# Kernel optimization log

Hardware: AMD Instinct MI355X
Metric: run time of the kernel (lower is better)

The kernel has to match this reference:

```python
"""Two layers of a hybrid parallel-branch backbone for a flow-matching generator over latent tokens.

Inputs:
  x      (BATCH, SEQ, D_MODEL)    noisy latent tokens (flattened grid, row = t // GRID_W, col = t % GRID_W)
  c      (BATCH, D_MODEL)         per-sample conditioning vector (timestep + pooled condition)
  ctx    (BATCH, CTX_LEN, D_MODEL) context tokens, an un-noised prefix processed by the same layers
  c_ctx  (D_MODEL,)               learned constant conditioning vector for context tokens
  per-layer weights stacked over DEPTH.
Output:
  (BATCH, SEQ, D_MODEL) latent stream after DEPTH layers.

Each layer: sandwich RMSNorm with adaLN shift/scale/gate, one combined input projection feeding two
parallel token mixers (windowed GQA with sink logits, differential attention), each widened with a SiLU
gate path, projected to D_MODEL, merged by per-channel sigmoid gates, then one output projection.
"""
import math
import jax, jax.numpy as jnp
from jax import lax
import numpy as np

D_MODEL = 2048
BATCH = 2
SEQ = 8192
DEPTH = 2

GRID_W = 64
CTX_LEN = 256
HEAD_DIM = 128
A_Q_HEADS = D_MODEL // HEAD_DIM
A_KV_HEADS = A_Q_HEADS // 4
A_GROUP = A_Q_HEADS // A_KV_HEADS
WINDOW = 128
BLOCK = 128
B_QK_DIM = HEAD_DIM
B_V_DIM = 2 * B_QK_DIM
B_HEADS = D_MODEL // B_V_DIM
A_WIDTH = A_Q_HEADS * HEAD_DIM
A_KV_WIDTH = A_KV_HEADS * HEAD_DIM
B_QK_WIDTH = B_HEADS * 2 * B_QK_DIM
B_WIDTH = B_HEADS * B_V_DIM
KV_SPLITS = (A_KV_WIDTH, A_KV_WIDTH, B_QK_WIDTH, B_WIDTH)
Q_SPLITS = (A_WIDTH, A_WIDTH, B_QK_WIDTH, B_WIDTH, D_MODEL, D_MODEL)
KV_COLS = sum(KV_SPLITS)
Q_COLS = sum(Q_SPLITS)
IN_COLS = KV_COLS + Q_COLS
ROPE_THETA = 10000.0
EPS = 1e-6
NEG = -1e30
ADA_STD = 0.5


def rmsnorm(x, g):
    xf = x.astype(jnp.float32)
    y = xf * lax.rsqrt(jnp.mean(xf * xf, axis=-1, keepdims=True) + EPS)
    return (y * g.astype(jnp.float32)).astype(x.dtype)


def split_cols(p, sizes):
    idx = np.cumsum(sizes)[:-1].tolist()
    return jnp.split(p, idx, axis=-1)


def axial_rope_tables(n_lat):
    rows = n_lat // GRID_W
    r = jnp.repeat(jnp.arange(rows, dtype=jnp.float32), GRID_W)
    col = jnp.tile(jnp.arange(GRID_W, dtype=jnp.float32), rows)
    n_freq = HEAD_DIM // 4
    inv = ROPE_THETA ** (-jnp.arange(n_freq, dtype=jnp.float32) / n_freq)
    ang = jnp.concatenate([r[:, None] * inv, col[:, None] * inv], axis=-1)
    return jnp.cos(ang), jnp.sin(ang)


def apply_rope(x, cos, sin):
    half = x.shape[-1] // 2
    x1, x2 = x[..., :half], x[..., half:]
    c = cos[None, :, None, :].astype(x.dtype)
    s = sin[None, :, None, :].astype(x.dtype)
    return jnp.concatenate([x1 * c - x2 * s, x2 * c + x1 * s], axis=-1)


def adaln(cvec, w, b):
    m = jax.nn.silu(cvec) @ w + b
    return jnp.split(m, 3, axis=-1)


def window_gqa_latent(q, k, v, k_ctx, v_ctx, sink):
    B, S = q.shape[0], q.shape[1]
    C = k_ctx.shape[1]
    nb = S // BLOCK
    scale = HEAD_DIM ** -0.5
    qb = q.reshape(B, nb, BLOCK, A_KV_HEADS, A_GROUP, HEAD_DIM) * scale
    pad = ((0, 0), (BLOCK, BLOCK), (0, 0), (0, 0))
    kb = jnp.pad(k, pad).reshape(B, nb + 2, BLOCK, A_KV_HEADS, HEAD_DIM)
    vb = jnp.pad(v, pad).reshape(B, nb + 2, BLOCK, A_KV_HEADS, HEAD_DIM)
    kw = jnp.concatenate([kb[:, :-2], kb[:, 1:-1], kb[:, 2:]], axis=2)
    vw = jnp.concatenate([vb[:, :-2], vb[:, 1:-1], vb[:, 2:]], axis=2)
    s_loc = jnp.einsum('bnqhgd,bnkhd->bnhgqk', qb, kw).astype(jnp.float32)
    blk = jnp.arange(nb)[:, None, None]
    qpos = blk * BLOCK + jnp.arange(BLOCK)[None, :, None]
    kpos = (blk - 1) * BLOCK + jnp.arange(3 * BLOCK)[None, None, :]
    valid = (kpos >= 0) & (kpos < S) & (jnp.abs(qpos - kpos) <= WINDOW)
    s_loc = jnp.where(valid[None, :, None, None], s_loc, NEG)
    s_ctx = jnp.einsum('bnqhgd,bchd->bnhgqc', qb, k_ctx).astype(jnp.float32)
    s_sink = jnp.broadcast_to(sink.astype(jnp.float32).reshape(1, 1, A_KV_HEADS, A_GROUP, 1, 1),
                              s_ctx.shape[:-1] + (1,))
    p = jax.nn.softmax(jnp.concatenate([s_loc, s_ctx, s_sink], axis=-1), axis=-1)
    p_loc = p[..., :3 * BLOCK].astype(v.dtype)
    p_ctx = p[..., 3 * BLOCK:3 * BLOCK + C].astype(v.dtype)
    o = (jnp.einsum('bnhgqk,bnkhd->bnqhgd', p_loc, vw)
         + jnp.einsum('bnhgqc,bchd->bnqhgd', p_ctx, v_ctx))
    return o.reshape(B, S, A_WIDTH)


def window_gqa_context(q, k, v, sink):
    B, C = q.shape[0], q.shape[1]
    qg = q.reshape(B, C, A_KV_HEADS, A_GROUP, HEAD_DIM) * (HEAD_DIM ** -0.5)
    s = jnp.einsum('bqhgd,bkhd->bhgqk', qg, k).astype(jnp.float32)
    s_sink = jnp.broadcast_to(sink.astype(jnp.float32).reshape(1, A_KV_HEADS, A_GROUP, 1, 1),
                              s.shape[:-1] + (1,))
    p = jax.nn.softmax(jnp.concatenate([s, s_sink], axis=-1), axis=-1)[..., :C].astype(v.dtype)
    o = jnp.einsum('bhgqk,bkhd->bqhgd', p, v)
    return o.reshape(B, C, A_WIDTH)


def diff_attn_latent(q, k_all, v_all, lam):
    B, S = q.shape[0], q.shape[1]
    nb = S // BLOCK
    qb = jnp.moveaxis(q.reshape(B, nb, BLOCK, B_HEADS, 2, B_QK_DIM) * (B_QK_DIM ** -0.5), 1, 0)

    def one_block(qblk):
        s = jnp.einsum('bqhmd,bkhmd->bhmqk', qblk, k_all).astype(jnp.float32)
        p = jax.nn.softmax(s, axis=-1)
        pd = (p[:, :, 0] - lam * p[:, :, 1]).astype(v_all.dtype)
        return jnp.einsum('bhqk,bkhe->bqhe', pd, v_all)

    o = lax.map(one_block, qb)
    return jnp.moveaxis(o, 0, 1).reshape(B, S, B_HEADS, B_V_DIM)


def diff_attn_context(q, k, v, lam):
    s = jnp.einsum('bqhmd,bkhmd->bhmqk', q * (B_QK_DIM ** -0.5), k).astype(jnp.float32)
    p = jax.nn.softmax(s, axis=-1)
    pd = (p[:, :, 0] - lam * p[:, :, 1]).astype(v.dtype)
    return jnp.einsum('bhqk,bkhe->bqhe', pd, v)


def diff_output(o, g_sub, lam_init):
    B, L = o.shape[0], o.shape[1]
    return (rmsnorm(o, g_sub) * (1.0 - lam_init)).reshape(B, L, B_WIDTH)


def branch_merge(o_a, z_a, o_b, z_b, g_a, g_b, wpa, wpb, wo):
    y_a = (o_a * jax.nn.silu(z_a)) @ wpa
    y_b = (o_b * jax.nn.silu(z_b)) @ wpb
    return (jax.nn.sigmoid(g_a) * y_a + jax.nn.sigmoid(g_b) * y_b) @ wo


def setup_inputs(seed: int = 0) -> dict:
    key = jax.random.key(seed)
    ks = jax.random.split(key, 16)
    f32 = jnp.float32
    D = D_MODEL
    nrm = lambda k, shape, s: jax.random.normal(k, shape, f32) * s
    return {
        "x": nrm(ks[0], (BATCH, SEQ, D), 1.0),
        "c": nrm(ks[1], (BATCH, D), 1.0),
        "ctx": nrm(ks[2], (BATCH, CTX_LEN, D), 1.0),
        "c_ctx": nrm(ks[3], (D,), 1.0),
        "w_ada": nrm(ks[4], (DEPTH, D, 3 * D), ADA_STD * D ** -0.5),
        "b_ada": nrm(ks[5], (DEPTH, 3 * D), 0.01),
        "g_pre": 1.0 + nrm(ks[6], (DEPTH, D), 0.02),
        "g_post": 1.0 + nrm(ks[7], (DEPTH, D), 0.02),
        "w_in": nrm(ks[8], (DEPTH, D, IN_COLS), D ** -0.5),
        "sink": nrm(ks[9], (DEPTH, A_Q_HEADS), 1.0),
        "lam_qk": nrm(ks[10], (DEPTH, 4, B_QK_DIM), 0.1),
        "g_subln": 1.0 + nrm(ks[11], (DEPTH, B_V_DIM), 0.02),
        "w_proj_a": nrm(ks[12], (DEPTH, A_WIDTH, D), A_WIDTH ** -0.5),
        "w_proj_b": nrm(ks[13], (DEPTH, B_WIDTH, D), B_WIDTH ** -0.5),
        "w_out": nrm(ks[14], (DEPTH, D, D), D ** -0.5),
    }


def reference(x, c, ctx, c_ctx, w_ada, b_ada, g_pre, g_post, w_in, sink, lam_qk, g_subln,
              w_proj_a, w_proj_b, w_out):
    B, S = x.shape[0], x.shape[1]
    C = ctx.shape[1]
    cos, sin = axial_rope_tables(S)
    for l in range(DEPTH):
        last = l == DEPTH - 1
        lam_init = 0.8 - 0.6 * math.exp(-0.3 * l)
        lq1, lk1, lq2, lk2 = [t.astype(jnp.float32) for t in lam_qk[l]]
        lam = jnp.exp(jnp.sum(lq1 * lk1)) - jnp.exp(jnp.sum(lq2 * lk2)) + lam_init

        sh_x, sc_x, gt_x = adaln(c, w_ada[l], b_ada[l])
        sh_c, sc_c, gt_c = adaln(c_ctx, w_ada[l], b_ada[l])
        hx = rmsnorm(x, g_pre[l]) * (1.0 + sc_x[:, None]) + sh_x[:, None]
        hc = rmsnorm(ctx, g_pre[l]) * (1.0 + sc_c) + sh_c

        px = hx @ w_in[l]
        k_a, v_a, k_b, v_b = split_cols(px[..., :KV_COLS], KV_SPLITS)
        q_a, z_a, q_b, z_b, g_a, g_b = split_cols(px[..., KV_COLS:], Q_SPLITS)
        q_a = apply_rope(q_a.reshape(B, S, A_Q_HEADS, HEAD_DIM), cos, sin)
        k_a = apply_rope(k_a.reshape(B, S, A_KV_HEADS, HEAD_DIM), cos, sin)
        v_a = v_a.reshape(B, S, A_KV_HEADS, HEAD_DIM)
        q_b = apply_rope(q_b.reshape(B, S, 2 * B_HEADS, B_QK_DIM), cos, sin).reshape(B, S, B_HEADS, 2, B_QK_DIM)
        k_b = apply_rope(k_b.reshape(B, S, 2 * B_HEADS, B_QK_DIM), cos, sin).reshape(B, S, B_HEADS, 2, B_QK_DIM)
        v_b = v_b.reshape(B, S, B_HEADS, B_V_DIM)

        pc_kv = hc @ w_in[l][:, :KV_COLS]
        kc_a, vc_a, kc_b, vc_b = split_cols(pc_kv, KV_SPLITS)
        kc_a = kc_a.reshape(B, C, A_KV_HEADS, HEAD_DIM)
        vc_a = vc_a.reshape(B, C, A_KV_HEADS, HEAD_DIM)
        kc_b = kc_b.reshape(B, C, B_HEADS, 2, B_QK_DIM)
        vc_b = vc_b.reshape(B, C, B_HEADS, B_V_DIM)

        o_a = window_gqa_latent(q_a, k_a, v_a, kc_a, vc_a, sink[l])
        k_all = jnp.concatenate([kc_b, k_b], axis=1)
        v_all = jnp.concatenate([vc_b, v_b], axis=1)
        o_b = diff_output(diff_attn_latent(q_b, k_all, v_all, lam), g_subln[l], lam_init)
        out_x = branch_merge(o_a, z_a, o_b, z_b, g_a, g_b, w_proj_a[l], w_proj_b[l], w_out[l])

        if not last:
            pc_q = hc @ w_in[l][:, KV_COLS:]
            qc_a, zc_a, qc_b, zc_b, gc_a, gc_b = split_cols(pc_q, Q_SPLITS)
            oc_a = window_gqa_context(qc_a.reshape(B, C, A_Q_HEADS, HEAD_DIM), kc_a, vc_a, sink[l])
            oc_b = diff_output(diff_attn_context(qc_b.reshape(B, C, B_HEADS, 2, B_QK_DIM), kc_b, vc_b, lam),
                               g_subln[l], lam_init)
            out_c = branch_merge(oc_a, zc_a, oc_b, zc_b, gc_a, gc_b, w_proj_a[l], w_proj_b[l], w_out[l])
            ctx = ctx + gt_c * rmsnorm(out_c, g_post[l])

        x = x + gt_x[:, None] * rmsnorm(out_x, g_post[l])
    return x
```

## Files before the change

### kernel.hip

```cpp
#include <hip/hip_runtime.h>
#include <hip/hip_bf16.h>
#include <hip/hip_cooperative_groups.h>
#include <cstdio>
#include <cstdint>
#include <cmath>
namespace cg = cooperative_groups;

constexpr int DM = 2048, NB = 2, SEQ = 8192, DEPTH = 2, CTX = 256;
constexpr int RPB = CTX + SEQ;
constexpr int MROWS = NB * RPB;
constexpr int INC = 17408;
constexpr int C_KA = 0, C_VA = 512, C_KB = 1024, C_VB = 3072, C_QA = 5120, C_ZA = 7168, C_QB = 9216, C_ZB = 11264, C_GA = 13312, C_GB = 15360;
constexpr float EPS = 1e-6f;

namespace pg8 {
#define PG8_LAS __attribute__((address_space(3)))
typedef unsigned short bf16_t;
typedef short bf16x8 __attribute__((ext_vector_type(8)));
typedef float f32x4 __attribute__((ext_vector_type(4)));
typedef unsigned u32x4 __attribute__((ext_vector_type(4)));
constexpr int BM = 256, BK = 64, HALF = 128, HTB = HALF * BK * 2  , STAGE_BYTES = 8 * HTB, NXCD = 8, WGM = 8;

__host__ __device__ __forceinline__ int lds_byte(int r, int c) { const int st = (r >> 4) * 2 + (c >> 5), rr = r & 15, cc = c & 31, ob = rr * 64 + cc * 2; return st * 1024 + (ob ^ (((ob >> 9) & 1) << 5)); }
__host__ __device__ __forceinline__ void stage_rc(int b, int& R, int& C) { const int st = b / 1024, sb = b % 1024, swz = sb ^ (((sb >> 9) & 1) << 5); R = (st >> 1) * 16 + swz / 64; C = (st & 1) * 32 + (swz % 64) / 2; }
// ... 354 lines not shown
    RESC(alB); __syncthreads();
    SBAR(); qkt(pA0, pA1, K_lds, qr, r32, hi); AMASK(pA0, pA1, j + 1);
    finishSM(pB0, pB1, alB, l_reg, pa0, pa1, pa2, pa3); SBAR();
    if (SDEPTH == 1 || j + 3 < NT) SLOAD(SE, TROW(j + 1 + SDEPTH)); SBAR();
    pv_d0(o, vb0 + (int)SHM_V, pa0, pa1, pa2, pa3); partialSM(pA0, pA1, m_reg, mnA, alA);
    __syncthreads(); SWAIT(); SWRITE(1, SO);
    RESC(alA); __syncthreads();
  }
  SBAR(); qkt(pB0, pB1, (bf16*)((char*)K_lds + SHM_K), qr, r32, hi); AMASK(pB0, pB1, NT - 1);
  finishSM(pA0, pA1, alA, l_reg, pa0, pa1, pa2, pa3); SBAR();
  pv_d0(o, vb0, pa0, pa1, pa2, pa3); partialSM(pB0, pB1, m_reg, mnB, alB);
  __syncthreads(); RESC(alB);
  finishSM(pB0, pB1, alB, l_reg, pa0, pa1, pa2, pa3); SBAR();
  pv_d0(o, vb0 + (int)SHM_V, pa0, pa1, pa2, pa3);
  l_reg += __builtin_amdgcn_exp2f(sinkl2 - m_reg * (SCALE * 1.4426950408889634f));
  if (hi == 0) li_l[r32] = l_reg; asm volatile("s_waitcnt lgkmcnt(0)" ::: "memory");
  float rli[16];
#pragma unroll
  for (int r = 0; r < 16; ++r) rli[r] = __builtin_amdgcn_rcpf(li_l[crow(r, hi)]);
  bf16* Ow = Ob + (long)(wid * QBLK) * LDO;
#pragma unroll
  for (int r = 0; r < 16; ++r) { int orow = crow(r, hi);
    for (int d0 = 0; d0 < 4; ++d0) { const float v = o[d0][r] * rli[r]; const unsigned u = __builtin_bit_cast(unsigned, v);
      Ow[(long)orow * LDO + d0 * 32 + r32] = (bf16)((u + 0x7fffu + ((u >> 16) & 1u)) >> 16); } }
  __syncthreads();
#undef TROW
#undef SLOAD
#undef SWRITE
#undef SWAIT
#undef RESC
#undef AMASK
}

template <int OFF> __device__ __forceinline__ bf16x8 k_read(int addr) { bf16x8 r; asm volatile("ds_read_b128 %0, %1 offset:%2" : "=&v"(r) : "v"(addr), "i"(OFF) : "memory"); return r; }
__device__ __forceinline__ void qkt_pipe(f32x16& p0, f32x16& p1, const bf16* Ks, const bf16x8* qr, int r32, int hi) {
  p0 = f32x16{}; p1 = f32x16{};
  const int kb = (int)(uintptr_t)Ks + r32 * 256, sw = (r32 & 7) << 4;
  const int e0 = kb + ((0 * 32 + hi * 16) ^ sw), e1 = kb + ((1 * 32 + hi * 16) ^ sw), e2 = kb + ((2 * 32 + hi * 16) ^ sw), e3 = kb + ((3 * 32 + hi * 16) ^ sw);
  bf16x8 a0, a1, b0, b1;
#define LGK(n) do { asm volatile("s_waitcnt lgkmcnt(" #n ")" ::: "memory"); SBAR(); } while (0)
#define MM(A0, A1, d) do { p0 = __builtin_amdgcn_mfma_f32_32x32x16_bf16(A0, qr[d], p0, 0, 0, 0); p1 = __builtin_amdgcn_mfma_f32_32x32x16_bf16(A1, qr[d], p1, 0, 0, 0); SBAR(); } while (0)
  a0 = k_read<0>(e0); a1 = k_read<8192>(e0); b0 = k_read<0>(e1); b1 = k_read<8192>(e1);
  LGK(2); MM(a0, a1, 0); a0 = k_read<0>(e2); a1 = k_read<8192>(e2);
  LGK(2); MM(b0, b1, 1); b0 = k_read<0>(e3); b1 = k_read<8192>(e3);
  LGK(2); MM(a0, a1, 2); a0 = k_read<128>(e0); a1 = k_read<8320>(e0);
  LGK(2); MM(b0, b1, 3); b0 = k_read<128>(e1); b1 = k_read<8320>(e1);
  LGK(2); MM(a0, a1, 4); a0 = k_read<128>(e2); a1 = k_read<8320>(e2);
  LGK(2); MM(b0, b1, 5); b0 = k_read<128>(e3); b1 = k_read<8320>(e3);
  LGK(2); MM(a0, a1, 6);
  LGK(0); MM(b0, b1, 7);
#undef LGK
#undef MM
}
struct VFr { s16x4 l0, h0, l1, h1, l2, h2, l3, h3; };
template <int DB> __device__ __forceinline__ void pv_ld(VFr& f, int vb) {
  constexpr int I = (DB >> 2) * 16384, D0 = DB & 3;
  f.l0 = tr_read<I + v_rd_off(D0, 0, 0)>(vb); f.h0 = tr_read<I + v_rd_off(D0, 0, 1)>(vb); f.l1 = tr_read<I + v_rd_off(D0, 1, 0)>(vb); f.h1 = tr_read<I + v_rd_off(D0, 1, 1)>(vb);
  f.l2 = tr_read<I + v_rd_off(D0, 2, 0)>(vb); f.h2 = tr_read<I + v_rd_off(D0, 2, 1)>(vb); f.l3 = tr_read<I + v_rd_off(D0, 3, 0)>(vb); f.h3 = tr_read<I + v_rd_off(D0, 3, 1)>(vb);
}
__device__ __forceinline__ void pv_mm(f32x16& od, const VFr& f, bf16x8 pa0, bf16x8 pa1, bf16x8 pa2, bf16x8 pa3) {
#define PK(L, H) (bf16x8){L[0], L[1], L[2], L[3], H[0], H[1], H[2], H[3]}
  od = __builtin_amdgcn_mfma_f32_32x32x16_bf16(pa0, PK(f.l0, f.h0), od, 0, 0, 0);
  od = __builtin_amdgcn_mfma_f32_32x32x16_bf16(pa1, PK(f.l1, f.h1), od, 0, 0, 0);
  od = __builtin_amdgcn_mfma_f32_32x32x16_bf16(pa2, PK(f.l2, f.h2), od, 0, 0, 0);
  od = __builtin_amdgcn_mfma_f32_32x32x16_bf16(pa3, PK(f.l3, f.h3), od, 0, 0, 0);
#undef PK
}
__device__ __forceinline__ void pv_all(f32x16* o, int vb, bf16x8 pa0, bf16x8 pa1, bf16x8 pa2, bf16x8 pa3) {
  VFr fa, fb;
#define W8() do { asm volatile("s_waitcnt lgkmcnt(8)" ::: "memory"); SBAR(); } while (0)
#define W0() do { asm volatile("s_waitcnt lgkmcnt(0)" ::: "memory"); SBAR(); } while (0)
  pv_ld<0>(fa, vb);
  pv_ld<1>(fb, vb); W8(); pv_mm(o[0], fa, pa0, pa1, pa2, pa3); SBAR();
  pv_ld<2>(fa, vb); W8(); pv_mm(o[1], fb, pa0, pa1, pa2, pa3); SBAR();
  pv_ld<3>(fb, vb); W8(); pv_mm(o[2], fa, pa0, pa1, pa2, pa3); SBAR();
  pv_ld<4>(fa, vb); W8(); pv_mm(o[3], fb, pa0, pa1, pa2, pa3); SBAR();
  pv_ld<5>(fb, vb); W8(); pv_mm(o[4], fa, pa0, pa1, pa2, pa3); SBAR();
  pv_ld<6>(fa, vb); W8(); pv_mm(o[5], fb, pa0, pa1, pa2, pa3); SBAR();
  pv_ld<7>(fb, vb); W8(); pv_mm(o[6], fa, pa0, pa1, pa2, pa3); SBAR();
  W0(); pv_mm(o[7], fb, pa0, pa1, pa2, pa3);
#undef W8
#undef W0
}
struct VH { s16x4 l0, h0, l1, h1; };
template <int DB, int KS> __device__ __forceinline__ void pv_ldh(VH& f, int vb) {
  constexpr int I = (DB >> 2) * 16384, D0 = DB & 3;
  f.l0 = tr_read<I + v_rd_off(D0, KS, 0)>(vb); f.h0 = tr_read<I + v_rd_off(D0, KS, 1)>(vb); f.l1 = tr_read<I + v_rd_off(D0, KS + 1, 0)>(vb); f.h1 = tr_read<I + v_rd_off(D0, KS + 1, 1)>(vb);
}
#define PKV(L, H) (bf16x8){L[0], L[1], L[2], L[3], H[0], H[1], H[2], H[3]}
#define PK4S(P, BASE, OUT) do { unsigned a0_ = cvtpk(P[BASE + 0], P[BASE + 1]), a1_ = cvtpk(P[BASE + 2], P[BASE + 3]);   \
    unsigned b0_ = cvtpk(P[BASE + 4], P[BASE + 5]), b1_ = cvtpk(P[BASE + 6], P[BASE + 7]);                              \
    auto r0_ = __builtin_amdgcn_permlane32_swap(a0_, b0_, false, false); auto r1_ = __builtin_amdgcn_permlane32_swap(a1_, b1_, false, false); \
    u32x4 w_ = {r0_[0], r1_[0], r0_[1], r1_[1]}; OUT = *reinterpret_cast<bf16x8*>(&w_); } while (0)
__device__ __forceinline__ void smpv_all(f32x16& p0, f32x16& p1, float alpha, float& l_reg, f32x16* o, int vb) {
  bf16x8 pa0, pa1, pa2, pa3; VH fa, fb; float s0 = 0.f, s1 = 0.f;
  PK4S(p0, 0, pa0); PK4S(p0, 8, pa1);
#define WL(n) do { asm volatile("s_waitcnt lgkmcnt(" #n ")" ::: "memory"); SBAR(); } while (0)
#define P1BLK(B, FC, FN, LAST) do { if (!(LAST)) pv_ldh<((B) + 1) & 7, 0>(FN, vb); if (LAST) WL(0); else WL(4); \
    o[B] = __builtin_amdgcn_mfma_f32_32x32x16_bf16(pa0, PKV(FC.l0, FC.h0), o[B], 0, 0, 0); \
    p1[2 * (B)] = __builtin_amdgcn_exp2f(p1[2 * (B)]); s0 += p0[2 * (B)]; s1 += p0[2 * (B) + 1]; SBAR(); \
    o[B] = __builtin_amdgcn_mfma_f32_32x32x16_bf16(pa1, PKV(FC.l1, FC.h1), o[B], 0, 0, 0); \
    p1[2 * (B) + 1] = __builtin_amdgcn_exp2f(p1[2 * (B) + 1]); if ((B) > 0) { s0 += p1[2 * (B) - 2]; s1 += p1[2 * (B) - 1]; } SBAR(); } while (0)
  pv_ldh<0, 0>(fa, vb);
  P1BLK(0, fa, fb, false); P1BLK(1, fb, fa, false); P1BLK(2, fa, fb, false); P1BLK(3, fb, fa, false);
  P1BLK(4, fa, fb, false); P1BLK(5, fb, fa, false); P1BLK(6, fa, fb, false); P1BLK(7, fb, fa, true);
  pv_ldh<0, 2>(fa, vb);
  s0 += p1[14]; s1 += p1[15];
  float ps = s0 + s1;
  { auto rr = __builtin_amdgcn_permlane32_swap(__float_as_uint(ps), __float_as_uint(ps), false, false); ps = __uint_as_float(rr[0]) + __uint_as_float(rr[1]); }
  l_reg = l_reg * alpha + ps;
  PK4S(p1, 0, pa2); PK4S(p1, 8, pa3); SBAR();
#define P2BLK(B, FC, FN, LAST) do { if (!(LAST)) pv_ldh<((B) + 1) & 7, 2>(FN, vb); if (LAST) WL(0); else WL(4); \
    o[B] = __builtin_amdgcn_mfma_f32_32x32x16_bf16(pa2, PKV(FC.l0, FC.h0), o[B], 0, 0, 0); \
    o[B] = __builtin_amdgcn_mfma_f32_32x32x16_bf16(pa3, PKV(FC.l1, FC.h1), o[B], 0, 0, 0); SBAR(); } while (0)
  P2BLK(0, fa, fb, false); P2BLK(1, fb, fa, false); P2BLK(2, fa, fb, false); P2BLK(3, fb, fa, false);
  P2BLK(4, fa, fb, false); P2BLK(5, fb, fa, false); P2BLK(6, fa, fb, false); P2BLK(7, fb, fa, true);
#undef WL
#undef P1BLK
#undef P2BLK
}
#undef PKV
#undef PK4S
#define ATT_LAS __attribute__((address_space(3)))
__device__ __forceinline__ void attn_body_v256(const bf16* __restrict__ Qb, const bf16* __restrict__ Kh, const bf16* __restrict__ Vh,
                                               bf16* __restrict__ Ob, int NT, ATT_LAS unsigned char* ldsl) {
  using St = Stage<bf16>;
  int tid_ = threadIdx.x; asm volatile("" : "+v"(tid_));
  const int tid = tid_, wid = __builtin_amdgcn_readfirstlane(tid >> 6), lane = tid & 63, r32 = lane & 31, hi = lane >> 5;
  char* lds = (char*)ldsl;
  char* V_lds = lds; char* K_lds = lds + 65536;
  float* ws = (float*)(lds + 98304) + wid * 64; float* li_l = ws; float* al_l = ws + 32;
  float m_reg = -1e30f, l_reg = 0; f32x16 o[8] = {}; bf16x8 qr[8];
  const bf16* Qw = Qb + (long)(wid * QBLK + r32) * LDQ + hi * 8;
#pragma unroll
  for (int d0 = 0; d0 < 8; ++d0) qr[d0] = St::ld8(Qw + d0 * 16);
  unsigned offK0, offV0;
  { const int row = wid * 4 + (lane >> 4), colB = ((lane & 15) * 16) ^ ((row & 7) << 4); offK0 = (unsigned)row * (LDK * 2) + (unsigned)colB;
    const int sub = wid * 2 + (lane >> 5), kkhi = sub >> 2, cblk = sub & 3, within = (lane & 31) * 16, kk = kkhi * 8 + (within >> 6);
    const int k = (kk & ~0xC) | ((kk & 4) << 1) | ((kk & 8) >> 1), c = cblk * 32 + ((within & 63) >> 1);
    offV0 = (unsigned)k * (LDK * 2) + (unsigned)c * 2; }
  const int vb0 = (int)(uintptr_t)V_lds + v_rd_base(lane);
#define DMA_TILE(j, buf) do { const char* kb_ = (const char*)Kh + (size_t)(j) * (64 * LDK * 2) + offK0; const char* vb_ = (const char*)Vh + (size_t)(j) * (64 * LDK * 2) + offV0; \
    _Pragma("unroll") for (int i_ = 0; i_ < 2; ++i_) __builtin_amdgcn_global_load_lds((const unsigned*)(kb_ + i_ * (32 * LDK * 2)), (ATT_LAS unsigned*)(ldsl + 65536 + (buf) * 16384 + (i_ * 8 + wid) * 1024), 16, 0, 0); \
    _Pragma("unroll") for (int i_ = 0; i_ < 4; ++i_) __builtin_amdgcn_global_load_lds((const unsigned*)(vb_ + (i_ & 1) * (32 * LDK * 2) + (i_ >> 1) * 256), (ATT_LAS unsigned*)(ldsl + (buf) * 32768 + (i_ * 8 + wid) * 1024), 16, 0, 0); } while (0)
#define RESC8(a) do { if (__any((a) < 1.f)) { if (hi == 0) al_l[r32] = (a); asm volatile("s_waitcnt lgkmcnt(0)" ::: "memory"); \
    for (int d = 0; d < 8; ++d) for (int r = 0; r < 16; ++r) o[d][r] *= al_l[crow(r, hi)]; } } while (0)
#define TILE_SYNC() do { asm volatile("s_waitcnt vmcnt(0)" ::: "memory"); __builtin_amdgcn_s_barrier(); asm volatile("" ::: "memory"); } while (0)
  f32x16 p0, p1; float mn, al;
#pragma unroll
  for (int d0 = 0; d0 < 8; ++d0) asm volatile("" : "+v"(qr[d0]));
  if (wid >= 4) __builtin_amdgcn_s_setprio(2);
  DMA_TILE(0, 0);
  for (int j = 0; j < NT; j += 2) {
    TILE_SYNC(); DMA_TILE(j + 1, 1);
    qkt_pipe(p0, p1, (const bf16*)K_lds, qr, r32, hi); partialSM(p0, p1, m_reg, mn, al); RESC8(al); SBAR();
    smpv_all(p0, p1, al, l_reg, o, vb0);
    TILE_SYNC(); if (j + 2 < NT) DMA_TILE(j + 2, 0);
    qkt_pipe(p0, p1, (const bf16*)(K_lds + 16384), qr, r32, hi); partialSM(p0, p1, m_reg, mn, al); RESC8(al); SBAR();
    smpv_all(p0, p1, al, l_reg, o, vb0 + 32768);
  }
  __builtin_amdgcn_s_setprio(0);
  if (hi == 0) li_l[r32] = l_reg; asm volatile("s_waitcnt lgkmcnt(0)" ::: "memory");
  float rli[16];
#pragma unroll
  for (int r = 0; r < 16; ++r) rli[r] = __builtin_amdgcn_rcpf(li_l[crow(r, hi)]);
  bf16* Ow = Ob + (long)(wid * QBLK) * LDO;
#pragma unroll
  for (int r = 0; r < 16; ++r) { int orow = crow(r, hi);
#pragma unroll
    for (int d0 = 0; d0 < 8; ++d0) { const float v = o[d0][r] * rli[r]; const unsigned u = __builtin_bit_cast(unsigned, v);
      Ow[(long)orow * LDO + d0 * 32 + r32] = (bf16)((u + 0x7fffu + ((u >> 16) & 1u)) >> 16); } }
#undef DMA_TILE
#undef RESC8
#undef TILE_SYNC
}
__device__ __forceinline__ void attn_body_a(const bf16* __restrict__ Qb, const bf16* __restrict__ Kh, const bf16* __restrict__ Vh, bf16* __restrict__ Ob,
                                            int NT, int NCT, int lo, int qpos0, const float* __restrict__ sk4, ATT_LAS unsigned char* ldsl) {
  using St = Stage<bf16>;
  int tid_ = threadIdx.x; asm volatile("" : "+v"(tid_));
  const int tid = tid_, wid = __builtin_amdgcn_readfirstlane(tid >> 6), lane = tid & 63, r32 = lane & 31, hi = lane >> 5;
  const int g = wid >> 1, rh = wid & 1;
  char* lds = (char*)ldsl;
  float* ws = (float*)(lds + 98304) + wid * 64; float* li_l = ws; float* al_l = ws + 32;
  float m_reg = -1e30f, l_reg = 0; f32x16 o[4] = {}; bf16x8 qr[8];
  const bf16* Qw = Qb + (long)(rh * QBLK + r32) * LDQ + g * 128 + hi * 8;
#pragma unroll
  for (int d0 = 0; d0 < 8; ++d0) qr[d0] = St::ld8(Qw + d0 * 16);
  const float sinkl2 = sk4[g] * 1.4426950408889634f;
  const int qi = qpos0 + rh * QBLK + r32;
  unsigned offK0, offV0;
  { const int row = wid * 4 + (lane >> 4), colB = ((lane & 15) * 16) ^ ((row & 7) << 4); offK0 = (unsigned)row * (LDK * 2) + (unsigned)colB;
    const int sub = wid * 2 + (lane >> 5), kkhi = sub >> 2, cblk = sub & 3, within = (lane & 31) * 16, kk = kkhi * 8 + (within >> 6);
    const int k = (kk & ~0xC) | ((kk & 4) << 1) | ((kk & 8) >> 1), c = cblk * 32 + ((within & 63) >> 1);
    offV0 = (unsigned)k * (LDK * 2) + (unsigned)c * 2; }
  const int vb0 = (int)(uintptr_t)lds + 16384 + v_rd_base(lane);
#define TROWA(j) (64 * (j) + ((j) >= NCT ? lo : 0))
#define DMA_TILE(j, sb) do { const size_t ro_ = (size_t)TROWA(j) * (LDK * 2); const char* kb_ = (const char*)Kh + ro_ + offK0; const char* vb_ = (const char*)Vh + ro_ + offV0; \
    _Pragma("unroll") for (int i_ = 0; i_ < 2; ++i_) { __builtin_amdgcn_global_load_lds((const unsigned*)(kb_ + i_ * (32 * LDK * 2)), (ATT_LAS unsigned*)(ldsl + (sb) + (i_ * 8 + wid) * 1024), 16, 0, 0); \
      __builtin_amdgcn_global_load_lds((const unsigned*)(vb_ + i_ * (32 * LDK * 2)), (ATT_LAS unsigned*)(ldsl + (sb) + 16384 + (i_ * 8 + wid) * 1024), 16, 0, 0); } } while (0)
#define RESC4(a) do { if (__any((a) < 1.f)) { if (hi == 0) al_l[r32] = (a); asm volatile("s_waitcnt lgkmcnt(0)" ::: "memory"); \
    for (int d = 0; d < 4; ++d) for (int r = 0; r < 16; ++r) o[d][r] *= al_l[crow(r, hi)]; } } while (0)
  f32x16 p0, p1; float mn, al; bf16x8 pa0, pa1, pa2, pa3;
#pragma unroll
  for (int d0 = 0; d0 < 8; ++d0) asm volatile("" : "+v"(qr[d0]));
  DMA_TILE(0, 0);
  int sb = 0;
  for (int j = 0; j < NT; ++j) {
    asm volatile("s_waitcnt vmcnt(0)" ::: "memory"); __builtin_amdgcn_s_barrier(); asm volatile("" ::: "memory");
    if (j + 1 < NT) DMA_TILE(j + 1, sb ^ 32768);
    qkt_pipe(p0, p1, (const bf16*)(lds + sb), qr, r32, hi);
    if (j >= NCT) band_mask(p0, p1, qi - (lo + 64 * (j - NCT)), hi);
    partialSM(p0, p1, m_reg, mn, al); RESC4(al); finishSM(p0, p1, al, l_reg, pa0, pa1, pa2, pa3); SBAR();
    pv_d0(o, vb0 + sb, pa0, pa1, pa2, pa3);
    sb ^= 32768;
  }
  l_reg += __builtin_amdgcn_exp2f(sinkl2 - m_reg * (SCALE * 1.4426950408889634f));
  if (hi == 0) li_l[r32] = l_reg; asm volatile("s_waitcnt lgkmcnt(0)" ::: "memory");
  float rli[16];
#pragma unroll
  for (int r = 0; r < 16; ++r) rli[r] = __builtin_amdgcn_rcpf(li_l[crow(r, hi)]);
  bf16* Ow = Ob + (long)(rh * QBLK) * LDO + g * 128;
#pragma unroll
  for (int r = 0; r < 16; ++r) { int orow = crow(r, hi);
#pragma unroll
    for (int d0 = 0; d0 < 4; ++d0) { const float v = o[d0][r] * rli[r]; const unsigned u = __builtin_bit_cast(unsigned, v);
      Ow[(long)orow * LDO + d0 * 32 + r32] = (bf16)((u + 0x7fffu + ((u >> 16) & 1u)) >> 16); } }
#undef TROWA
#undef DMA_TILE
#undef RESC4
}
}

constexpr size_t MiB = 1u << 20;
constexpr size_t SLOT = (size_t)MROWS * DM * 2;
constexpr size_t WS_MOD = 0;
constexpr size_t WS_BAR = 1 * MiB, WS_BAR_BYTES = 16384;
constexpr size_t WS_COS = 2 * MiB, WS_SIN = 4 * MiB;
constexpr size_t WS_CTX1 = 6 * MiB;
constexpr size_t WS_WINT = 16 * MiB;
constexpr size_t WS_WPT = WS_WINT + 68 * MiB;
constexpr size_t WS_PX = WS_WPT + 48 * MiB;
constexpr size_t WS_S0 = WS_PX + (size_t)MROWS * INC * 2;
constexpr size_t WS_END = WS_S0 + 5 * SLOT;
static_assert(WS_END <= 4ull * DEPTH * DM * INC * 4, "workspace map exceeds the guaranteed 4x largest tensor");

constexpr int NWAVES = 8;
constexpr int LDS_BYTES = 147456;

#define GAS __attribute__((address_space(1)))
#define LAS __attribute__((address_space(3)))
typedef unsigned short bf16;
typedef unsigned v4u __attribute__((ext_vector_type(4)));
typedef unsigned v2u __attribute__((ext_vector_type(2)));
typedef float f32x4 __attribute__((ext_vector_type(4)));
#define LDS_WAIT() asm volatile("s_waitcnt lgkmcnt(0)" ::: "memory")
__device__ __forceinline__ unsigned f2bf(float f) { unsigned u = __builtin_bit_cast(unsigned, f); return (u + 0x7fffu + ((u >> 16) & 1u)) >> 16; }
__device__ __forceinline__ unsigned pk2(float lo, float hi) { return f2bf(lo) | (f2bf(hi) << 16); }
__device__ __forceinline__ float bflo(unsigned w) { return __builtin_bit_cast(float, w << 16); }
__device__ __forceinline__ float bfhi(unsigned w) { return __builtin_bit_cast(float, w & 0xffff0000u); }
__device__ __forceinline__ float siluf(float x) { return x / (1.f + __expf(-x)); }
__device__ __forceinline__ float sigmf(float x) { return 1.f / (1.f + __expf(-x)); }

struct Frame {
    LAS unsigned char* lds;
    int vcu, G;
    const float *x, *c, *ctx, *c_ctx, *w_ada, *b_ada, *g_pre, *g_post, *w_in, *sink, *lam_qk, *g_subln, *w_pa, *w_pb, *w_out;
    float* out; unsigned char* ws;
};

#define XB_TMO      128
#define XB_XCNT(j)  (256  + 64 * (j))
#define XB_XSUB(j)  (1280 + 64 * (j))
#define XB_XGEN(j)  (2304 + 64 * (j))
#define XB_TOP      3328
#define XB_TOPGEN   3392
#define XCD_BAR_WORDS 3456
#define XB_SPIN_CAP (1u << 18)

__device__ __forceinline__ unsigned xb_ld(unsigned* p)              { return __hip_atomic_load(p, __ATOMIC_RELAXED, __HIP_MEMORY_SCOPE_AGENT); }
__device__ __forceinline__ unsigned xb_add(unsigned* p, unsigned v) { return __hip_atomic_fetch_add(p, v, __ATOMIC_RELAXED, __HIP_MEMORY_SCOPE_AGENT); }
__device__ __forceinline__ unsigned xb_xcc_id() { return (unsigned)__builtin_amdgcn_s_getreg((3 << 11) | 20) & 0xFu; }
#define XB_SPIN(cond, bar) do { unsigned _sp = 0; while (cond) { __builtin_amdgcn_s_sleep(1); \
    if ((++_sp & 255u) == 0u) { if (xb_ld(&(bar)[XB_TMO])) break; if (_sp > XB_SPIN_CAP) { atomicAdd(&(bar)[XB_TMO], 1u); break; } } } } while (0)

struct XcdBarrier {
    unsigned* bar; unsigned x;
    volatile LAS unsigned* st;
};

__device__ __forceinline__ XcdBarrier xcd_barrier_post(unsigned* bar, volatile LAS unsigned* st) {
    XcdBarrier b; b.bar = bar; b.x = xb_xcc_id(); b.st = st;
    if (threadIdx.x == 0) (void)xb_add(&bar[XB_XCNT(b.x)], 1u);
    return b;
}
__device__ __forceinline__ void xcd_barrier_complete(unsigned* bar, unsigned x, unsigned& nloc, unsigned& nx) {
    const unsigned G = gridDim.x * gridDim.y * gridDim.z;
    unsigned sum, cnt, mine, sp = 0u;
    for (;;) {
        sum = 0u; cnt = 0u; mine = 0u;
#pragma unroll
        for (unsigned j = 0; j < 16; ++j) { const unsigned c = xb_ld(&bar[XB_XCNT(j)]); sum += c; cnt += (c > 0u) ? 1u : 0u; mine = (j == x) ? c : mine; }
        if (sum == G) break;
        __builtin_amdgcn_s_sleep(1);
        if ((++sp & 255u) == 0u) { if (xb_ld(&bar[XB_TMO])) break; if (sp > XB_SPIN_CAP) { atomicAdd(&bar[XB_TMO], 1u); break; } }
    }
    nloc = mine > 0u ? mine : 1u; nx = cnt > 0u ? cnt : 1u;
}

__device__ __forceinline__ void xcd_barrier(const XcdBarrier& b) {
    asm volatile("s_waitcnt vmcnt(0)" ::: "memory");
    __syncthreads();
    if (threadIdx.x == 0) {
        unsigned* bar = b.bar;
        __builtin_amdgcn_s_waitcnt(0);
        unsigned nloc = b.st[0], nx = b.st[1];
        if (nloc == 0u) { xcd_barrier_complete(bar, b.x, nloc, nx); b.st[0] = nloc; b.st[1] = nx; }
        const unsigned old = xb_add(&bar[XB_XSUB(b.x)], 1u);
        const unsigned gen = old / nloc;
        if (old + 1u == (gen + 1u) * nloc) {
            __builtin_amdgcn_fence(__ATOMIC_RELEASE, "agent");
            asm volatile("s_waitcnt vmcnt(0)" ::: "memory");
            const unsigned og = xb_add(&bar[XB_TOP], 1u);
            const unsigned tg = og / nx;
            if (og + 1u == (tg + 1u) * nx) xb_add(&bar[XB_TOPGEN], 1u);
            else XB_SPIN(xb_ld(&bar[XB_TOPGEN]) == tg, bar);
            __builtin_amdgcn_fence(__ATOMIC_ACQUIRE, "agent");
            xb_add(&bar[XB_XGEN(b.x)], 1u);
            asm volatile("s_waitcnt vmcnt(0)" ::: "memory");
        } else {
            XB_SPIN(xb_ld(&bar[XB_XGEN(b.x)]) == gen, bar);
// ... 191 lines not shown
__device__ __forceinline__ void ph_merge(Frame& F, int l) {
    FRESH_IDS
    const bf16* PX = (const bf16*)(F.ws + WS_PX);
    const bf16* YA = (const bf16*)(F.ws + WS_S0); const bf16* YB = (const bf16*)(F.ws + WS_S0 + SLOT); bf16* MG = (bf16*)(F.ws + WS_S0 + 2 * SLOT);
    const unsigned total = (unsigned)MROWS * (DM / 8);
    for (unsigned i = (unsigned)(F.vcu * NWAVES * 64 + tid); i < total; i += (unsigned)(F.G * NWAVES * 64)) {
        const unsigned row = i >> 8, c = (i & 255) * 8;
        if (l != 0 && (row % RPB) < CTX) continue;
        const v4u ya = *(const v4u*)(YA + (size_t)row * DM + c), yb = *(const v4u*)(YB + (size_t)row * DM + c);
        const v4u ga = *(const v4u*)(PX + (size_t)row * INC + C_GA + c), gb = *(const v4u*)(PX + (size_t)row * INC + C_GB + c);
        v4u o;
#define MRG(W) o.W = pk2(sigmf(bflo(ga.W)) * bflo(ya.W) + sigmf(bflo(gb.W)) * bflo(yb.W), sigmf(bfhi(ga.W)) * bfhi(ya.W) + sigmf(bfhi(gb.W)) * bfhi(yb.W));
        MRG(x) MRG(y) MRG(z) MRG(w)
#undef MRG
        *(v4u*)(MG + (size_t)row * DM + c) = o;
    }
}

__device__ __forceinline__ void ph_res(Frame& F, int l, const float* xcur, const float* ctxcur) {
    FRESH_IDS
    const bf16* OX = (const bf16*)(F.ws + WS_S0 + 3 * SLOT);
    bf16* H = (bf16*)(F.ws + WS_S0);
    const float* gp = F.g_post + (size_t)l * DM;
    const bool nxt = (l + 1 < DEPTH);
    const float* gpn = F.g_pre + (size_t)(l + 1) * DM;
    GW_LOOP(row, MROWS) {
        const int b = row / RPB, rr = row % RPB; const float* src; float* dst; int v;
        if (rr < CTX) { if (!nxt) continue; src = ctxcur + (size_t)(b * CTX + rr) * DM; dst = nullptr; v = 2; }
        else { src = xcur + (size_t)(b * SEQ + rr - CTX) * DM; dst = F.out + (size_t)(b * SEQ + rr - CTX) * DM; v = b; }
        const float* gt = (const float*)(F.ws + WS_MOD) + (size_t)(l * 3 + v) * 6144 + 2 * DM;
        f32x4 ov[8]; float s = 0.f;
#pragma unroll
        for (int j = 0; j < 8; ++j) { const v2u w = *(const v2u*)(OX + (size_t)row * DM + 4 * (lane + 64 * j));
            ov[j] = (f32x4){bflo(w.x), bfhi(w.x), bflo(w.y), bfhi(w.y)}; s += (ov[j].x * ov[j].x + ov[j].y * ov[j].y) + (ov[j].z * ov[j].z + ov[j].w * ov[j].w); }
        const float rs = rsqrtf(wave_sum(s) * (1.f / DM) + EPS);
        float s2 = 0.f;
#pragma unroll
        for (int j = 0; j < 8; ++j) { const int q = lane + 64 * j;
            const f32x4 g = ((const f32x4*)gp)[q], gate = ((const f32x4*)gt)[q], xr = ((const f32x4*)src)[q];
            ov[j] = xr + gate * ((ov[j] * rs) * g);
            if (dst) ((f32x4*)dst)[q] = ov[j];
            s2 += (ov[j].x * ov[j].x + ov[j].y * ov[j].y) + (ov[j].z * ov[j].z + ov[j].w * ov[j].w); }
        if (nxt) {
            const float* md = (const float*)(F.ws + WS_MOD) + (size_t)((l + 1) * 3 + v) * 6144;
            const float rs2 = rsqrtf(wave_sum(s2) * (1.f / DM) + EPS);
#pragma unroll
            for (int j = 0; j < 8; ++j) { const int q = lane + 64 * j;
                const f32x4 g = ((const f32x4*)gpn)[q], sh = ((const f32x4*)md)[q], sc = ((const f32x4*)(md + DM))[q];
                const f32x4 y = (ov[j] * rs2) * g * (sc + 1.f) + sh;
                v2u o; o.x = pk2(y.x, y.y); o.y = pk2(y.z, y.w);
                *(v2u*)(H + (size_t)row * DM + 4 * q) = o; }
        }
    }
}

__device__ __forceinline__ void run_gemm_in(Frame& F, const bf16* A, const bf16* Bt, bf16* O) {
    pg8::Gemm g{A, Bt, MROWS, INC, DM}; pg8::RowSkipOrder S; S.init(INC, F.G, (int)blockIdx.x, false);
    pg8::EpiRope E{O, INC, (const float*)(F.ws + WS_COS), (const float*)(F.ws + WS_SIN)};
    pg8::gemm_phase<pg8::EpiRope, pg8::RowSkipOrder, true, true>(F.lds, g, S, E);
}
__device__ __forceinline__ void run_gemm_skip(Frame& F, const bf16* A, const bf16* Bt, bf16* O, bool skip) {
    pg8::Gemm g{A, Bt, MROWS, DM, DM}; pg8::RowSkipOrder S; S.init(DM, F.G, (int)blockIdx.x, skip);
    pg8::EpiBf16 E{O, DM};
    pg8::gemm_phase<pg8::EpiBf16, pg8::RowSkipOrder, true, true>(F.lds, g, S, E);
}
template <bool ADD>
__device__ __forceinline__ void run_gemm_gate(Frame& F, const bf16* A, const bf16* Bt, bf16* O, const bf16* T, const bf16* G, bool skip) {
    const int cid = ADD ? (int)((blockIdx.x + F.G / 2) % F.G) : (int)blockIdx.x;
    pg8::Gemm g{A, Bt, MROWS, DM, DM}; pg8::RowSkipOrder S; S.init(DM, F.G, cid, skip);
    pg8::EpiGate<ADD> E{O, T, G, DM, INC};
    pg8::gemm_phase<pg8::EpiGate<ADD>, pg8::RowSkipOrder, true, true>(F.lds, g, S, E);
}

struct Args { const float* in[15]; float* out; unsigned char* ws; };
__global__ void __launch_bounds__(NWAVES * 64, 2) fwd_mega(Args args) {
    extern __shared__ __attribute__((aligned(16))) unsigned char lds[];
    cg::grid_group grid = cg::this_grid();
    Frame F;
    F.lds = (LAS unsigned char*)lds;
    F.G = gridDim.x; { const int bx = blockIdx.x; F.vcu = (F.G % 8 == 0) ? (bx % 8) * (F.G / 8) + bx / 8 : bx; }
    F.x = args.in[0]; F.c = args.in[1]; F.ctx = args.in[2]; F.c_ctx = args.in[3]; F.w_ada = args.in[4]; F.b_ada = args.in[5]; F.g_pre = args.in[6]; F.g_post = args.in[7];
    F.w_in = args.in[8]; F.sink = args.in[9]; F.lam_qk = args.in[10]; F.g_subln = args.in[11]; F.w_pa = args.in[12]; F.w_pb = args.in[13]; F.w_out = args.in[14];
    F.out = args.out; F.ws = args.ws;
    volatile LAS unsigned* MISC = (volatile LAS unsigned*)(F.lds + 131072 + 320);
    if (threadIdx.x < 32) MISC[threadIdx.x] = 0u;
    __syncthreads();
    const XcdBarrier bar = xcd_barrier_post((unsigned*)(F.ws + WS_BAR), MISC + 8);
    bf16* WinT = (bf16*)(F.ws + WS_WINT); bf16* WpT = (bf16*)(F.ws + WS_WPT); bf16* PX = (bf16*)(F.ws + WS_PX);
    bf16* S0 = (bf16*)(F.ws + WS_S0); bf16* S1 = (bf16*)(F.ws + WS_S0 + SLOT); bf16* S2 = (bf16*)(F.ws + WS_S0 + 2 * SLOT); bf16* S3 = (bf16*)(F.ws + WS_S0 + 3 * SLOT); bf16* S4 = (bf16*)(F.ws + WS_S0 + 4 * SLOT);

    ph_prologue(F);
    grid.sync();
#pragma unroll 1
    for (int l = 0; l < DEPTH; ++l) {
        const float* xcur = (l == 0) ? F.x : F.out;
        const float* ctxcur = (l == 0) ? F.ctx : (const float*)(F.ws + WS_CTX1);
        if (l == 0) { ph_hnorm(F, l, xcur, ctxcur); xcd_barrier(bar); }
        run_gemm_in(F, S0, WinT, PX);
        xcd_barrier(bar);
        ph_attn(F, l, (char*)lds);
        xcd_barrier(bar);
        ph_post(F, l);
        if (l + 1 < DEPTH) ph_convert_win(F, l + 1);
        xcd_barrier(bar);
        run_gemm_gate<false>(F, S3, WpT + (size_t)(l * 3 + 0) * DM * DM, S0, S0, PX + C_GA, l != 0);
        xcd_barrier(bar);
        run_gemm_gate<true>(F, S4, WpT + (size_t)(l * 3 + 1) * DM * DM, S2, S0, PX + C_GB, l != 0);
        xcd_barrier(bar);
        run_gemm_skip(F, S2, WpT + (size_t)(l * 3 + 2) * DM * DM, S3, l != 0);
        xcd_barrier(bar);
        ph_res(F, l, xcur, ctxcur);
        if (l + 1 < DEPTH) xcd_barrier(bar);
    }
}

extern "C" void kernel_launch(void* const* d_in, const int* in_sizes, int n_in, void* d_out, int out_size, void* d_ws, size_t ws_size, hipStream_t stream) {
    static int grid = 0;
    if (grid == 0) {
        if (n_in != 15 || out_size != NB * SEQ * DM || ws_size < WS_END) { fprintf(stderr, "kernel_launch: unexpected shapes: n_in %d out %d ws %zu (need %zu)\n", n_in, out_size, ws_size, (size_t)WS_END); grid = -1; return; }
        int dev = 0, cus = 0, per_cu = 0;
        if (hipGetDevice(&dev) != hipSuccess || hipDeviceGetAttribute(&cus, hipDeviceAttributeMultiprocessorCount, dev) != hipSuccess) { grid = -1; return; }
        if (hipFuncSetAttribute((const void*)fwd_mega, hipFuncAttributeMaxDynamicSharedMemorySize, LDS_BYTES) != hipSuccess) { fprintf(stderr, "kernel_launch: hipFuncSetAttribute failed\n"); grid = -1; return; }
        if (hipOccupancyMaxActiveBlocksPerMultiprocessor(&per_cu, (const void*)fwd_mega, NWAVES * 64, LDS_BYTES) != hipSuccess || per_cu < 1) { fprintf(stderr, "kernel_launch: occupancy query says %d\n", per_cu); per_cu = 1; }
        (void)hipGetLastError();
        grid = cus * per_cu;
    }
    if (grid < 0) return;
    if (hipMemsetAsync((char*)d_ws + WS_BAR, 0, WS_BAR_BYTES, stream) != hipSuccess) { fprintf(stderr, "kernel_launch: memset of the barrier words failed\n"); return; }
    Args a{};
    for (int i = 0; i < 15; ++i) a.in[i] = (const float*)d_in[i];
    a.out = (float*)d_out; a.ws = (unsigned char*)d_ws;
    void* kargs[] = {&a};
    hipError_t e = hipLaunchCooperativeKernel((const void*)fwd_mega, dim3(grid), dim3(NWAVES * 64), kargs, LDS_BYTES, stream);
    if (e != hipSuccess) fprintf(stderr, "kernel_launch: cooperative launch failed: %s (grid %d)\n", hipGetErrorString(e), grid);
}
```

Measured before the change: 7.360 ms.

## Triple-buffer attention K/V tiles and interleave DMA issue into PV MFMA loop

Restructures the attention inner loop from a double-buffered, two-tiles-per-iteration schedule to a triple-buffered ring of 48 KB K+V stages. The next-next tile's global-to-LDS loads are issued between the PV MFMAs inside smpv_all. The wait becomes a partial vmcnt(6) in place of a full drain, which lets loads stay in flight across tiles. LDS use grows to about 146 KB and the scratch and MISC offsets move, which could reduce occupancy and relies on the vmcnt counting being correct.

Result: no change. 7.331 ms (-0.4%).

```diff
diff --git a/kernel.hip b/kernel.hip
--- a/kernel.hip
+++ b/kernel.hip
@@ -460,6 +460,7 @@
 #undef W8
 #undef W0
 }
+#define ATT_LAS __attribute__((address_space(3)))
 struct VH { s16x4 l0, h0, l1, h1; };
 template <int DB, int KS> __device__ __forceinline__ void pv_ldh(VH& f, int vb) {
   constexpr int I = (DB >> 2) * 16384, D0 = DB & 3;
@@ -470,7 +471,8 @@
     unsigned b0_ = cvtpk(P[BASE + 4], P[BASE + 5]), b1_ = cvtpk(P[BASE + 6], P[BASE + 7]);                              \
     auto r0_ = __builtin_amdgcn_permlane32_swap(a0_, b0_, false, false); auto r1_ = __builtin_amdgcn_permlane32_swap(a1_, b1_, false, false); \
     u32x4 w_ = {r0_[0], r1_[0], r0_[1], r1_[1]}; OUT = *reinterpret_cast<bf16x8*>(&w_); } while (0)
-__device__ __forceinline__ void smpv_all(f32x16& p0, f32x16& p1, float alpha, float& l_reg, f32x16* o, int vb) {
+__device__ __forceinline__ void smpv_all(f32x16& p0, f32x16& p1, float alpha, float& l_reg, f32x16* o, int vb,
+                                         const char* kb, const char* vbg, ATT_LAS unsigned char* kdst, ATT_LAS unsigned char* vdst, bool dma) {
   bf16x8 pa0, pa1, pa2, pa3; VH fa, fb; float s0 = 0.f, s1 = 0.f;
   PK4S(p0, 0, pa0); PK4S(p0, 8, pa1);
 #define WL(n) do { asm volatile("s_waitcnt lgkmcnt(" #n ")" ::: "memory"); SBAR(); } while (0)
@@ -488,26 +490,27 @@
   { auto rr = __builtin_amdgcn_permlane32_swap(__float_as_uint(ps), __float_as_uint(ps), false, false); ps = __uint_as_float(rr[0]) + __uint_as_float(rr[1]); }
   l_reg = l_reg * alpha + ps;
   PK4S(p1, 0, pa2); PK4S(p1, 8, pa3); SBAR();
+#define DMAP(B) do { if (dma) { if ((B) < 2) __builtin_amdgcn_global_load_lds((const unsigned*)(kb + (B) * (32 * LDK * 2)), (ATT_LAS unsigned*)(kdst + (B) * 8192), 16, 0, 0); \
+      else if ((B) < 6) __builtin_amdgcn_global_load_lds((const unsigned*)(vbg + (((B) - 2) & 1) * (32 * LDK * 2) + (((B) - 2) >> 1) * 256), (ATT_LAS unsigned*)(vdst + ((B) - 2) * 8192), 16, 0, 0); } } while (0)
 #define P2BLK(B, FC, FN, LAST) do { if (!(LAST)) pv_ldh<((B) + 1) & 7, 2>(FN, vb); if (LAST) WL(0); else WL(4); \
-    o[B] = __builtin_amdgcn_mfma_f32_32x32x16_bf16(pa2, PKV(FC.l0, FC.h0), o[B], 0, 0, 0); \
+    o[B] = __builtin_amdgcn_mfma_f32_32x32x16_bf16(pa2, PKV(FC.l0, FC.h0), o[B], 0, 0, 0); DMAP(B); \
     o[B] = __builtin_amdgcn_mfma_f32_32x32x16_bf16(pa3, PKV(FC.l1, FC.h1), o[B], 0, 0, 0); SBAR(); } while (0)
   P2BLK(0, fa, fb, false); P2BLK(1, fb, fa, false); P2BLK(2, fa, fb, false); P2BLK(3, fb, fa, false);
   P2BLK(4, fa, fb, false); P2BLK(5, fb, fa, false); P2BLK(6, fa, fb, false); P2BLK(7, fb, fa, true);
 #undef WL
 #undef P1BLK
 #undef P2BLK
+#undef DMAP
 }
 #undef PKV
 #undef PK4S
-#define ATT_LAS __attribute__((address_space(3)))
 __device__ __forceinline__ void attn_body_v256(const bf16* __restrict__ Qb, const bf16* __restrict__ Kh, const bf16* __restrict__ Vh,
                                                bf16* __restrict__ Ob, int NT, ATT_LAS unsigned char* ldsl) {
   using St = Stage<bf16>;
   int tid_ = threadIdx.x; asm volatile("" : "+v"(tid_));
   const int tid = tid_, wid = __builtin_amdgcn_readfirstlane(tid >> 6), lane = tid & 63, r32 = lane & 31, hi = lane >> 5;
   char* lds = (char*)ldsl;
-  char* V_lds = lds; char* K_lds = lds + 65536;
-  float* ws = (float*)(lds + 98304) + wid * 64; float* li_l = ws; float* al_l = ws + 32;
+  float* ws = (float*)(lds + 147456) + wid * 64; float* li_l = ws; float* al_l = ws + 32;
   float m_reg = -1e30f, l_reg = 0; f32x16 o[8] = {}; bf16x8 qr[8];
   const bf16* Qw = Qb + (long)(wid * QBLK + r32) * LDQ + hi * 8;
 #pragma unroll
@@ -517,10 +520,10 @@
     const int sub = wid * 2 + (lane >> 5), kkhi = sub >> 2, cblk = sub & 3, within = (lane & 31) * 16, kk = kkhi * 8 + (within >> 6);
     const int k = (kk & ~0xC) | ((kk & 4) << 1) | ((kk & 8) >> 1), c = cblk * 32 + ((within & 63) >> 1);
     offV0 = (unsigned)k * (LDK * 2) + (unsigned)c * 2; }
-  const int vb0 = (int)(uintptr_t)V_lds + v_rd_base(lane);
-#define DMA_TILE(j, buf) do { const char* kb_ = (const char*)Kh + (size_t)(j) * (64 * LDK * 2) + offK0; const char* vb_ = (const char*)Vh + (size_t)(j) * (64 * LDK * 2) + offV0; \
-    _Pragma("unroll") for (int i_ = 0; i_ < 2; ++i_) __builtin_amdgcn_global_load_lds((const unsigned*)(kb_ + i_ * (32 * LDK * 2)), (ATT_LAS unsigned*)(ldsl + 65536 + (buf) * 16384 + (i_ * 8 + wid) * 1024), 16, 0, 0); \
-    _Pragma("unroll") for (int i_ = 0; i_ < 4; ++i_) __builtin_amdgcn_global_load_lds((const unsigned*)(vb_ + (i_ & 1) * (32 * LDK * 2) + (i_ >> 1) * 256), (ATT_LAS unsigned*)(ldsl + (buf) * 32768 + (i_ * 8 + wid) * 1024), 16, 0, 0); } while (0)
+  const int vb0 = (int)(uintptr_t)lds + 16384 + v_rd_base(lane);
+#define DMA_TILE(j, sbo) do { const char* kb_ = (const char*)Kh + (size_t)(j) * (64 * LDK * 2) + offK0; const char* vb_ = (const char*)Vh + (size_t)(j) * (64 * LDK * 2) + offV0; \
+    _Pragma("unroll") for (int i_ = 0; i_ < 2; ++i_) __builtin_amdgcn_global_load_lds((const unsigned*)(kb_ + i_ * (32 * LDK * 2)), (ATT_LAS unsigned*)(ldsl + (sbo) + (i_ * 8 + wid) * 1024), 16, 0, 0); \
+    _Pragma("unroll") for (int i_ = 0; i_ < 4; ++i_) __builtin_amdgcn_global_load_lds((const unsigned*)(vb_ + (i_ & 1) * (32 * LDK * 2) + (i_ >> 1) * 256), (ATT_LAS unsigned*)(ldsl + (sbo) + 16384 + (i_ * 8 + wid) * 1024), 16, 0, 0); } while (0)
 #define RESC8(a) do { if (__any((a) < 1.f)) { if (hi == 0) al_l[r32] = (a); asm volatile("s_waitcnt lgkmcnt(0)" ::: "memory"); \
     for (int d = 0; d < 8; ++d) for (int r = 0; r < 16; ++r) o[d][r] *= al_l[crow(r, hi)]; } } while (0)
 #define TILE_SYNC() do { asm volatile("s_waitcnt vmcnt(0)" ::: "memory"); __builtin_amdgcn_s_barrier(); asm volatile("" ::: "memory"); } while (0)
@@ -528,14 +531,15 @@
 #pragma unroll
   for (int d0 = 0; d0 < 8; ++d0) asm volatile("" : "+v"(qr[d0]));
   if (wid >= 4) __builtin_amdgcn_s_setprio(2);
-  DMA_TILE(0, 0);
-  for (int j = 0; j < NT; j += 2) {
-    TILE_SYNC(); DMA_TILE(j + 1, 1);
-    qkt_pipe(p0, p1, (const bf16*)K_lds, qr, r32, hi); partialSM(p0, p1, m_reg, mn, al); RESC8(al); SBAR();
-    smpv_all(p0, p1, al, l_reg, o, vb0);
-    TILE_SYNC(); if (j + 2 < NT) DMA_TILE(j + 2, 0);
-    qkt_pipe(p0, p1, (const bf16*)(K_lds + 16384), qr, r32, hi); partialSM(p0, p1, m_reg, mn, al); RESC8(al); SBAR();
-    smpv_all(p0, p1, al, l_reg, o, vb0 + 32768);
+  DMA_TILE(0, 0); DMA_TILE(1, 49152);
+  int sb = 0, sb2 = 98304;
+  for (int j = 0; j < NT; ++j) {
+    if (j + 1 < NT) asm volatile("s_waitcnt vmcnt(6)" ::: "memory"); else asm volatile("s_waitcnt vmcnt(0)" ::: "memory");
+    __builtin_amdgcn_s_barrier(); asm volatile("" ::: "memory");
+    qkt_pipe(p0, p1, (const bf16*)(lds + sb), qr, r32, hi); partialSM(p0, p1, m_reg, mn, al); RESC8(al); SBAR();
+    smpv_all(p0, p1, al, l_reg, o, vb0 + sb, (const char*)Kh + (size_t)(j + 2) * (64 * LDK * 2) + offK0, (const char*)Vh + (size_t)(j + 2) * (64 * LDK * 2) + offV0,
+             ldsl + sb2 + wid * 1024, ldsl + sb2 + 16384 + wid * 1024, j + 2 < NT);
+    sb = (sb == 98304) ? 0 : sb + 49152; sb2 = (sb2 == 98304) ? 0 : sb2 + 49152;
   }
   __builtin_amdgcn_s_setprio(0);
   if (hi == 0) li_l[r32] = l_reg; asm volatile("s_waitcnt lgkmcnt(0)" ::: "memory");
@@ -623,7 +627,7 @@
 static_assert(WS_END <= 4ull * DEPTH * DM * INC * 4, "workspace map exceeds the guaranteed 4x largest tensor");
 
 constexpr int NWAVES = 8;
-constexpr int LDS_BYTES = 147456;
+constexpr int LDS_BYTES = 149760;
 
 #define GAS __attribute__((address_space(1)))
 #define LAS __attribute__((address_space(3)))
@@ -981,7 +985,7 @@
     F.x = args.in[0]; F.c = args.in[1]; F.ctx = args.in[2]; F.c_ctx = args.in[3]; F.w_ada = args.in[4]; F.b_ada = args.in[5]; F.g_pre = args.in[6]; F.g_post = args.in[7];
     F.w_in = args.in[8]; F.sink = args.in[9]; F.lam_qk = args.in[10]; F.g_subln = args.in[11]; F.w_pa = args.in[12]; F.w_pb = args.in[13]; F.w_out = args.in[14];
     F.out = args.out; F.ws = args.ws;
-    volatile LAS unsigned* MISC = (volatile LAS unsigned*)(F.lds + 131072 + 320);
+    volatile LAS unsigned* MISC = (volatile LAS unsigned*)(F.lds + 149504);
     if (threadIdx.x < 32) MISC[threadIdx.x] = 0u;
     __syncthreads();
     const XcdBarrier bar = xcd_barrier_post((unsigned*)(F.ws + WS_BAR), MISC + 8);
```
